# Kernel tuning notes

Measured on AMD Instinct MI355X. Metric: run time of the kernel, lower is better.

Reference implementation:

```python
import math
import jax, jax.numpy as jnp
from jax import lax

D_MODEL = 2048
BATCH = 1
SEQ = 16384
DEPTH = 4
DEC_BATCH = 8
DEC_SEQ = 64
PAST_LEN = 2048

CHUNK = 64
N_MIXERS = 3
ROPE_THETA = 10000.0
EPS = 1e-6

A_HD = 64
A_VD = 2 * A_HD
A_HEADS = D_MODEL // A_VD
A_W = A_HEADS * A_VD
Q_BLOCK = 128

R_DK = 256
R_HEADS = D_MODEL // R_DK
R_DV = 2 * R_DK
R_QK = R_HEADS * R_DK
R_V = R_HEADS * R_DV

M_CHUNK = 128
M_GROUPS = 8
M_W = 2 * D_MODEL
M_GD = M_W // M_GROUPS

N_A = (DEPTH + 2) // 3
N_B = (DEPTH + 1) // 3
N_C = DEPTH // 3


def rms_norm(x, w):
    xf = x.astype(jnp.float32)
    y = xf * lax.rsqrt(jnp.mean(xf * xf, axis=-1, keepdims=True) + EPS)
    return (y * w.astype(jnp.float32)).astype(x.dtype)


def rms_norm_plain(x):
    xf = x.astype(jnp.float32)
    return xf * lax.rsqrt(jnp.mean(xf * xf, axis=-1, keepdims=True) + EPS)


def split_heads(x, heads):
    return x.reshape(x.shape[:-1] + (heads, x.shape[-1] // heads))


def rope(x, pos):
    d = x.shape[-1]
    inv = ROPE_THETA ** (-jnp.arange(0, d, 2, dtype=jnp.float32) / d)
    ang = pos.astype(jnp.float32)[:, None] * inv[None, :]
    cos = jnp.cos(ang)[None, :, None, :]
    sin = jnp.sin(ang)[None, :, None, :]
    xf = x.astype(jnp.float32)
    x1, x2 = xf[..., : d // 2], xf[..., d // 2:]
    return jnp.concatenate([x1 * cos - x2 * sin, x2 * cos + x1 * sin], axis=-1).astype(x.dtype)


def diff_lambda(lq1, lk1, lq2, lk2, lam_init):
    f = lambda a: a.astype(jnp.float32)
    return jnp.exp(jnp.sum(f(lq1) * f(lk1))) - jnp.exp(jnp.sum(f(lq2) * f(lk2))) + lam_init


def diff_project(h, pos, w_in, q_gain, k_gain):
    z = h @ w_in
    q, k, v, g = jnp.split(z, 4, axis=-1)
    q = rope(rms_norm(split_heads(q, 2 * A_HEADS), q_gain), pos)
    k = rope(rms_norm(split_heads(k, 2 * A_HEADS), k_gain), pos)
    v = split_heads(v, A_HEADS)
    return q, k, v, g


def diff_attend(q, k, v, q_pos, k_pos, lam):
    b, t = q.shape[:2]
    s_len = k.shape[1]
    sc = jnp.einsum('bthd,bshd->bhts', q.astype(jnp.float32), k.astype(jnp.float32)) * (A_HD ** -0.5)
    visible = k_pos[None, :] < ((q_pos // CHUNK + 1) * CHUNK)[:, None]
    sc = jnp.where(visible[None, None], sc, -jnp.inf)
    p = jax.nn.softmax(sc, axis=-1).reshape(b, A_HEADS, 2, t, s_len)
    a = p[:, :, 0] - lam * p[:, :, 1]
    return jnp.einsum('bhts,bshe->bthe', a, v.astype(jnp.float32))


def diff_output(o, g, sub_gain, lam_init, w_out):
    o = rms_norm(o, sub_gain) * (1.0 - lam_init)
    o = o.reshape(o.shape[:2] + (A_W,)).astype(g.dtype) * jax.nn.silu(g)
    return o @ w_out


def diff_attn_prompt(h, pos, w_in, w_out, q_gain, k_gain, lam, lam_init, sub_gain):
    q, k, v, g = diff_project(h, pos, w_in, q_gain, k_gain)
    b, s = h.shape[:2]
    nb = s // Q_BLOCK
    qb = jnp.moveaxis(q.reshape(b, nb, Q_BLOCK, 2 * A_HEADS, A_HD), 1, 0)
    pb = pos.reshape(nb, Q_BLOCK)
    o = lax.map(lambda blk: diff_attend(blk[0], k, v, blk[1], pos, lam), (qb, pb))
    o = jnp.moveaxis(o, 0, 1).reshape(b, s, A_HEADS, A_VD)
    return diff_output(o, g, sub_gain, lam_init, w_out), k, v


def diff_attn_sample(h, pos, k_past, v_past, w_in, w_out, q_gain, k_gain, lam, lam_init, sub_gain):
    q, k, v, g = diff_project(h, pos, w_in, q_gain, k_gain)
    k_all = jnp.concatenate([k_past.astype(k.dtype), k], axis=1)
    v_all = jnp.concatenate([v_past.astype(v.dtype), v], axis=1)
    k_pos = jnp.arange(k_all.shape[1], dtype=jnp.int32)
    o = diff_attend(q, k_all, v_all, pos, k_pos, lam)
    return diff_output(o, g, sub_gain, lam_init, w_out), k, v


def ret_log_gamma():
    return jnp.log1p(-(2.0 ** (-5.0 - jnp.arange(R_HEADS, dtype=jnp.float32))))


def ret_project(h, pos, w_in):
    z = h @ w_in
    q, k, v, g = jnp.split(z, [R_QK, 2 * R_QK, 2 * R_QK + R_V], axis=-1)
    q = rope(split_heads(q, R_HEADS), pos)
    k = rope(split_heads(k, R_HEADS), pos) * (R_DK ** -0.5)
    v = split_heads(v, R_HEADS)
    return q, k, v, g


def retention_chunk(state, q, k, v):
    L = q.shape[1]
    lg = ret_log_gamma()
    idx = jnp.arange(L, dtype=jnp.float32)
    diff = idx[:, None] - idx[None, :]
    decay = jnp.where(diff >= 0, jnp.exp(lg[:, None, None] * jnp.maximum(diff, 0.0)), 0.0)
    qf, kf, vf = q.astype(jnp.float32), k.astype(jnp.float32), v.astype(jnp.float32)
    inner = jnp.einsum('bihd,bjhd->bhij', qf, kf) * decay[None]
    o = jnp.einsum('bhij,bjhe->bihe', inner, vf)
    cross_decay = jnp.exp(lg[None, :] * (idx[:, None] + 1.0))
    o = o + jnp.einsum('bihd,bhde->bihe', qf, state) * cross_decay[None, :, :, None]
    k_decay = jnp.exp(lg[:, None] * (L - 1.0 - idx[None, :]))
    new_state = state * jnp.exp(lg * L)[None, :, None, None] + jnp.einsum('bjhd,bjhe,hj->bhde', kf, vf, k_decay)
    return new_state, o


def ret_output(o, g, w_out):
    o = rms_norm_plain(o)
    o = o.reshape(o.shape[:2] + (R_V,)).astype(g.dtype) * jax.nn.silu(g)
    return o @ w_out


def retention_prompt(h, pos, w_in, w_out):
    q, k, v, g = ret_project(h, pos, w_in)
    b, s = h.shape[:2]
    nc = s // CHUNK
    to_chunks = lambda a: jnp.moveaxis(a.reshape((b, nc, CHUNK) + a.shape[2:]), 1, 0)
    s0 = jnp.zeros((b, R_HEADS, R_DK, R_DV), jnp.float32)
    s_fin, o = lax.scan(lambda st, xs: retention_chunk(st, xs[0], xs[1], xs[2]), s0,
                        (to_chunks(q), to_chunks(k), to_chunks(v)))
    o = jnp.moveaxis(o, 0, 1).reshape(b, s, R_HEADS, R_DV)
    return ret_output(o, g, w_out), s_fin


def retention_sample(h, pos, state, w_in, w_out):
    q, k, v, g = ret_project(h, pos, w_in)
    s_new, o = retention_chunk(state.astype(jnp.float32), q, k, v)
    return ret_output(o, g, w_out), s_new


def cmlp_branch(h, w_in, w_out, v_gain, w_s, b_s, chunk_len):
    z = h @ w_in
    u, v, g = jnp.split(z, 3, axis=-1)
    v = rms_norm(jax.nn.gelu(v), v_gain)
    b, s = h.shape[:2]
    nc = s // chunk_len
    vc = v.reshape(b, nc, chunk_len, M_GROUPS, M_GD)
    w = jnp.tril(w_s[:, :chunk_len, :chunk_len])
    mix = jnp.einsum('gij,bcjgd->bcigd', w, vc) + b_s[:, :chunk_len].T[None, None, :, :, None]
    y = jax.nn.gelu(u) * mix.reshape(b, s, M_W).astype(u.dtype) * jax.nn.silu(g)
    return y @ w_out, v


def setup_inputs(seed: int = 0) -> dict:
    key = jax.random.key(seed)
    ks = jax.random.split(key, 24)
    nrm = lambda k, shape, scale: jax.random.normal(k, shape, jnp.float32) * scale
    gain = lambda k, shape: 1.0 + 0.01 * jax.random.normal(k, shape, jnp.float32)
    return {
        "x_prompt": nrm(ks[0], (BATCH, SEQ, D_MODEL), 1.0),
        "x_sample": nrm(ks[1], (DEC_BATCH, DEC_SEQ, D_MODEL), 1.0),
        "cache_k_attn": nrm(ks[2], (N_A, DEC_BATCH, PAST_LEN, 2 * A_HEADS, A_HD), 1.0),
        "cache_v_attn": nrm(ks[3], (N_A, DEC_BATCH, PAST_LEN, A_HEADS, A_VD), 1.0),
        "state_ret": nrm(ks[4], (N_B, DEC_BATCH, R_HEADS, R_DK, R_DV), 0.1),
        "norm_w": gain(ks[5], (DEPTH, D_MODEL)),
        "a_w_in": nrm(ks[6], (N_A, D_MODEL, 4 * A_W), D_MODEL ** -0.5),
        "a_w_out": nrm(ks[7], (N_A, A_W, D_MODEL), A_W ** -0.5),
        "a_q_gain": gain(ks[8], (N_A, A_HD)),
        "a_k_gain": gain(ks[9], (N_A, A_HD)),
        "a_lam_q1": nrm(ks[10], (N_A, A_HD), 0.1),
        "a_lam_k1": nrm(ks[11], (N_A, A_HD), 0.1),
        "a_lam_q2": nrm(ks[12], (N_A, A_HD), 0.1),
        "a_lam_k2": nrm(ks[13], (N_A, A_HD), 0.1),
        "a_sub_gain": gain(ks[14], (N_A, A_VD)),
        "r_w_in": nrm(ks[15], (N_B, D_MODEL, 2 * R_QK + 2 * R_V), D_MODEL ** -0.5),
        "r_w_out": nrm(ks[16], (N_B, R_V, D_MODEL), R_V ** -0.5),
        "c_w_in": nrm(ks[17], (N_C, D_MODEL, 3 * M_W), D_MODEL ** -0.5),
        "c_w_out": nrm(ks[18], (N_C, M_W, D_MODEL), M_W ** -0.5),
        "c_v_gain": gain(ks[19], (N_C, M_W)),
        "c_w_s": nrm(ks[20], (N_C, M_GROUPS, M_CHUNK, M_CHUNK), M_CHUNK ** -0.5),
        "c_b_s": 1.0 + nrm(ks[21], (N_C, M_GROUPS, M_CHUNK), 0.1),
    }


def reference(x_prompt, x_sample, cache_k_attn, cache_v_attn, state_ret, norm_w,
              a_w_in, a_w_out, a_q_gain, a_k_gain, a_lam_q1, a_lam_k1, a_lam_q2, a_lam_k2, a_sub_gain,
              r_w_in, r_w_out, c_w_in, c_w_out, c_v_gain, c_w_s, c_b_s):
    hp, hs = x_prompt, x_sample
    s_len = x_prompt.shape[1]
    dec_len = x_sample.shape[1]
    past = cache_k_attn.shape[2]
    pos_p = jnp.arange(s_len, dtype=jnp.int32)
    pos_s = past + jnp.arange(dec_len, dtype=jnp.int32)

    kp_l, vp_l, ks_l, vs_l = [], [], [], []
    sp_l, ss_l, vm_l = [], [], []
    for i in range(DEPTH):
        kind = i % N_MIXERS
        j = i // N_MIXERS
        np_in = rms_norm(hp, norm_w[i])
        ns_in = rms_norm(hs, norm_w[i])
        if kind == 0:
            lam_init = 0.8 - 0.6 * math.exp(-0.3 * i)
            lam = diff_lambda(a_lam_q1[j], a_lam_k1[j], a_lam_q2[j], a_lam_k2[j], lam_init)
            yp, kp, vp = diff_attn_prompt(np_in, pos_p, a_w_in[j], a_w_out[j], a_q_gain[j], a_k_gain[j],
                                          lam, lam_init, a_sub_gain[j])
            ys, kn, vn = diff_attn_sample(ns_in, pos_s, cache_k_attn[j], cache_v_attn[j], a_w_in[j], a_w_out[j],
                                          a_q_gain[j], a_k_gain[j], lam, lam_init, a_sub_gain[j])
            kp_l.append(kp); vp_l.append(vp); ks_l.append(kn); vs_l.append(vn)
        elif kind == 1:
            yp, st_p = retention_prompt(np_in, pos_p, r_w_in[j], r_w_out[j])
            ys, st_s = retention_sample(ns_in, pos_s, state_ret[j], r_w_in[j], r_w_out[j])
            sp_l.append(st_p); ss_l.append(st_s)
        else:
            yp, _ = cmlp_branch(np_in, c_w_in[j], c_w_out[j], c_v_gain[j], c_w_s[j], c_b_s[j], M_CHUNK)
            ys, v_s = cmlp_branch(ns_in, c_w_in[j], c_w_out[j], c_v_gain[j], c_w_s[j], c_b_s[j], dec_len)
            vm_l.append(v_s)
        hp = hp + yp.astype(hp.dtype)
        hs = hs + ys.astype(hs.dtype)

    return (hp, hs, jnp.stack(kp_l), jnp.stack(vp_l), jnp.stack(ks_l), jnp.stack(vs_l),
            jnp.stack(sp_l), jnp.stack(ss_l), jnp.stack(vm_l))
```

## Files before the change

### kernel.hip

```cpp
#include <hip/hip_runtime.h>
#include <cstdio>
#include <cstdint>

__device__ __forceinline__ int lane_now() { int l; asm volatile("v_mbcnt_lo_u32_b32 %0, -1, 0\n\tv_mbcnt_hi_u32_b32 %0, -1, %0" : "=v"(l)); return l; }
namespace pg8 {
#define PG8_LAS __attribute__((address_space(3)))
typedef unsigned short bf16_t;
typedef short bf16x8 __attribute__((ext_vector_type(8)));
typedef float f32x4 __attribute__((ext_vector_type(4)));
typedef unsigned u32x4 __attribute__((ext_vector_type(4)));
constexpr int BM = 256, BK = 64, HALF = 128, HTB = HALF * BK * 2, STAGE_BYTES = 8 * HTB, NXCD = 8, WGM = 4;

__host__ __device__ __forceinline__ int lds_byte(int r, int c) { const int st = (r >> 4) * 2 + (c >> 5), rr = r & 15, cc = c & 31, ob = rr * 64 + cc * 2; return st * 1024 + (ob ^ (((ob >> 9) & 1) << 5)); }
__host__ __device__ __forceinline__ void stage_rc(int b, int& R, int& C) { const int st = b / 1024, sb = b % 1024, swz = sb ^ (((sb >> 9) & 1) << 5); R = (st >> 1) * 16 + swz / 64; C = (st & 1) * 32 + (swz % 64) / 2; }
__host__ __device__ __forceinline__ int perm32(int rho) { const int n = rho >> 4, i = rho & 15; return 8 * (i >> 2) + 4 * n + (i & 3); }

struct Unit { int pm, pn; const char* a; const char* b; };
struct GemmP { int lda, ldb, nt; };

struct StaticOrder {
    int nM, nN, nwg, G, c; const char* A; const char* B; size_t ta, tb;
    __host__ __device__ void init(int nM_, int nN_, int G_, int c_, const void* A_, const void* B_, int lda, int ldb) { nM = nM_; nN = nN_; nwg = nM * nN; G = G_; c = c_; A = (const char*)A_; B = (const char*)B_; ta = (size_t)BM * lda * 2; tb = (size_t)BM * ldb * 2; }
    __host__ __device__ bool next(int i, Unit& u) const {
        const long L = (long)i * G + c; if (L >= nwg) return false;
// ... 300 lines not shown
}

constexpr int RING_OFF = 0, RING_BYTES = 139264;
constexpr int MISC_OFF = RING_BYTES;
constexpr int LDS_BYTES = 147456;
struct Args { const float* in[N_IN]; float* out; unsigned char* ws; int ph_lo, ph_hi; };
struct Frame {
    LAS unsigned char* lds; int tid, lane, wave, G, bid;
    const float* const* in; float* out; unsigned char* ws;
};

__device__ __forceinline__ void p0_transpose_item(const float* W, int K, int N, bf16* WT, LAS float* scr, int item, int lane, const float* ksc = nullptr) {
    const int nblk = N / 32, kb = item / nblk, nb = item % nblk, k0 = 64 * kb, n0 = 32 * nb;
    float w_[32];
#pragma unroll
    for (int i = 0; i < 32; ++i) w_[i] = NT_LOAD(W + (size_t)(k0 + 2 * i + (lane >> 5)) * N + n0 + (lane & 31));
#pragma unroll
    for (int i = 0; i < 32; ++i) { const int kk = 2 * i + (lane >> 5); scr[kk * 33 + (lane & 31)] = ksc ? w_[i] * ksc[k0 + kk] : w_[i]; }
    LDS_WAIT(); asm volatile("" ::: "memory");
    const int c = lane & 7;
#pragma unroll
    for (int j = 0; j < 4; ++j) { const int n = (lane >> 3) + 8 * j; const LAS float* s = scr + (8 * c) * 33 + n;
        v4u o; o.x = pk2(s[0 * 33], s[1 * 33]); o.y = pk2(s[2 * 33], s[3 * 33]); o.z = pk2(s[4 * 33], s[5 * 33]); o.w = pk2(s[6 * 33], s[7 * 33]);
        *(GAS v4u*)(WT + (size_t)(n0 + n) * K + k0 + 8 * c) = o; }
    LDS_WAIT(); asm volatile("" ::: "memory");
}
__device__ __forceinline__ void transpose_weight(Frame& F, const float* W, int K, int N, bf16* WT) {
    LAS float* scr = (LAS float*)(F.lds + RING_OFF + F.wave * 16384);
    const int gw = F.bid * NWAVES + F.wave, NGW = F.G * NWAVES, nitems = (K / 64) * (N / 32);
    for (int it = gw; it < nitems; it += NGW) p0_transpose_item(W, K, N, WT, scr, it, F.lane);
}
__device__ __forceinline__ void norm_rows(Frame& F, const float* src_p, const float* src_s, const float* w, bf16* XN) {
    const int gw = F.bid * NWAVES + F.wave, NGW = F.G * NWAVES;
    for (int m = gw; m < MT; m += NGW) {
        const float* xrow = (m < MP) ? src_p + (size_t)m * DM : src_s + (size_t)(m - MP) * DM;
        const GAS f32x4* xr = (const GAS f32x4*)xrow + F.lane; const GAS f32x4* wr = (const GAS f32x4*)w + F.lane;
        f32x4 v[8]; float s = 0.f;
#pragma unroll
        for (int j = 0; j < 8; ++j) { v[j] = __builtin_nontemporal_load((const f32x4*)(xrow) + F.lane + 64 * j); s += (v[j].x * v[j].x + v[j].y * v[j].y) + (v[j].z * v[j].z + v[j].w * v[j].w); }
        const float rstd = 1.f / sqrtf(wave_sum(s) * (1.f / DM) + EPS);
        GAS v2u* o8 = (GAS v2u*)(XN + (size_t)m * DM) + F.lane;
#pragma unroll
        for (int j = 0; j < 8; ++j) { const f32x4 g = wr[64 * j]; v2u o; o.x = pk2(v[j].x * rstd * g.x, v[j].y * rstd * g.y); o.y = pk2(v[j].z * rstd * g.z, v[j].w * rstd * g.w); o8[64 * j] = o; }
    }
}
__device__ __forceinline__ void cache_cvt(Frame& F, const float* ck, const float* cv, bf16* KC, bf16* VC) {
    const size_t nvec = (size_t)NB * PAST * DM / 4;
    const size_t gt = (size_t)F.bid * NTHR + F.tid, NG = (size_t)F.G * NTHR;
    for (size_t i = gt; i < 2 * nvec; i += NG) {
        const bool isv = i >= nvec; const size_t e = (isv ? i - nvec : i) * 4;
        const size_t brow = e / DM, col = e % DM, b = brow / PAST, t = brow % PAST;
        const f32x4 x = *(const GAS f32x4*)((isv ? cv : ck) + e);
        v2u o; o.x = pk2(x.x, x.y); o.y = pk2(x.z, x.w);
        *(GAS v2u*)((isv ? VC : KC) + ((b * KCROWS + t) * DM + col)) = o;
    }
}
__device__ __forceinline__ int tw_chunks(int K, int N) { return (K / 64) * (N / 32) / 64; }
__device__ __forceinline__ void tw_run(Frame& F, const float* W, int K, int N, bf16* WT, int c, const float* ksc = nullptr) {
    LAS float* scr = (LAS float*)(F.lds + RING_OFF + F.wave * 16384);
#pragma unroll 1
    for (int i = 0; i < 8; ++i) p0_transpose_item(W, K, N, WT, scr, c * 64 + F.wave * 8 + i, F.lane, ksc);
}
constexpr int CC_CHUNKS = 2 * (NB * PAST * DM / 4) / 8192;
__device__ __forceinline__ void cc_run(Frame& F, const float* ck, const float* cv, bf16* KC, bf16* VC, int c) {
    const bool isv = c >= CC_CHUNKS / 2; const int brow0 = (isv ? c - CC_CHUNKS / 2 : c) * 16, b = brow0 / PAST, t0 = brow0 % PAST;
    const float* src = (isv ? cv : ck) + (size_t)brow0 * DM + F.tid * 4;
    bf16* dst = (isv ? VC : KC) + ((size_t)b * KCROWS + t0) * DM + F.tid * 4;
    f32x4 x[16];
#pragma unroll
    for (int k = 0; k < 16; ++k) x[k] = NT_LOAD((const f32x4*)(src + (size_t)k * DM));
#pragma unroll
    for (int k = 0; k < 16; ++k) { v2u o; o.x = pk2(x[k].x, x[k].y); o.y = pk2(x[k].z, x[k].w); *(GAS v2u*)(dst + (size_t)k * DM) = o; }
// ... 217 lines not shown
    bf16x8 kf[8];
#pragma unroll
    for (int j = 0; j < 8; ++j) kf[j] = *(const __attribute__((address_space(3))) bf16x8*)(kp0 + (j >> 1) * 2048 + (j & 1) * 512);
    int ks_cur = 0  , vs_prev = 2  ;
#define DA_TOP(t) \
        DA_WAIT_BAR(4);                                          \
        const int ks_next = (ks_cur == 2) ? 0 : ks_cur + 1, vs_cur = (vs_prev == 2) ? 0 : vs_prev + 1, vs_next = (vs_cur == 2) ? 0 : vs_cur + 1; \
        DmaJob dj; { const int tk_ = ((t) + 3) < NT ? ((t) + 3) : NT - 1, tv_ = ((t) + 1) < NT ? ((t) + 1) : NT - 1; dj.kp = ksrc + (long)tk_ * 64 * DM; dj.vp = vsrc + (long)tv_ * 64 * DM; \
          dj.kd0 = (unsigned)__builtin_amdgcn_readfirstlane(kdst + ks_cur * KSLOT); dj.kd1 = dj.kd0 + 8192u; dj.vd0 = (unsigned)__builtin_amdgcn_readfirstlane(vdst + vs_next * VSLOT); dj.vd1 = dj.vd0 + 8192u; }     \
        const lds_cptr kpn = kp0 + ks_next * KSLOT; const lds_cptr vp = vp0 + vs_prev * VSLOT; (void)kpn; (void)vp
#define DA_ROT() do { ks_cur = ks_next; vs_prev = vs_cur; } while (0)
    f32x16 pA0 = f32x16{}, pA1 = f32x16{}, pB0 = f32x16{}, pB1 = f32x16{};
#define DA_IDLE() do { dma_piece(dj, 0); dma_piece(dj, 1); dma_piece(dj, 2); dma_piece(dj, 3); } while (0)
    if (wid >= 4) __builtin_amdgcn_s_setprio(1);
    int t = 0;
    const bool odd = ((wt - 1) & 1) != 0;
    { DA_TOP(0); if (wt > 0) { if (odd) step2<true, false>(kpn, vp, qr, kf, o, pw, l_reg, dj, pB0, pB1, pA0, pA1); else step2<true, false>(kpn, vp, qr, kf, o, pw, l_reg, dj, pA0, pA1, pB0, pB1); } else DA_IDLE(); DA_ROT(); }
    t = 1;
    if (wt > 0 && odd) { DA_TOP(t); step2<true, true>(kpn, vp, qr, kf, o, pw, l_reg, dj, pA0, pA1, pB0, pB1); DA_ROT(); ++t; }
    for (; t + 1 < wt; t += 2) {
        { DA_TOP(t);     step2<true, true>(kpn, vp, qr, kf, o, pw, l_reg, dj, pB0, pB1, pA0, pA1); DA_ROT(); }
        { DA_TOP(t + 1); step2<true, true>(kpn, vp, qr, kf, o, pw, l_reg, dj, pA0, pA1, pB0, pB1); DA_ROT(); }
    }
    if (wt > 0) { DA_TOP(t); step2<false, true>(kpn, vp, qr, kf, o, pw, l_reg, dj, pB0, pB1, pA0, pA1); DA_ROT(); ++t; }
    for (; t <= NT; ++t) { DA_TOP(t); DA_IDLE(); DA_ROT(); }
#undef DA_IDLE
#undef DA_TOP
#undef DA_ROT
    __builtin_amdgcn_s_setprio(0);
    { auto rr = __builtin_amdgcn_permlane32_swap(__float_as_uint(l_reg), __float_as_uint(l_reg), false, false); l_reg = __uint_as_float(rr[0]) + __uint_as_float(rr[1]); }
    if (hi == 0) wsf[r32] = l_reg;
    DA_WAIT_BAR(0);
    if (has_next) unit_prologue(nxt, lds0, lane, wid, qr);
    float rli[16];
#pragma unroll
    for (int r = 0; r < 16; ++r) { const float lq = wsf[crow(r, hi)]; rli[r] = (s == 0 ? 1.f : -lam) / lq; }
    int le = lane; asm volatile("" : "+v"(le));
    const int r32e = le & 31, hie = le >> 5;
    float* xch = (float*)(shm + 65536 + g * XCHB);
    if (s == 1 && wt > 0) {
#pragma unroll
        for (int db = 0; db < 4; ++db)
#pragma unroll
            for (int r = 0; r < 16; ++r) xch[(db * 16 + r) * 64 + le] = o[db][r] * rli[r];
    }
    asm volatile("s_waitcnt lgkmcnt(0)\n\ts_barrier" ::: "memory");
    if (s == 0 && wt > 0) {
#pragma unroll
        for (int db = 0; db < 4; ++db)
#pragma unroll
            for (int r = 0; r < 16; ++r) o[db][r] = o[db][r] * rli[r] + xch[(db * 16 + r) * 64 + le];
        asm volatile("s_waitcnt lgkmcnt(0)" ::: "memory");
#pragma unroll
        for (int db = 0; db < 4; ++db)
#pragma unroll
            for (int r = 0; r < 16; ++r) xch[crow(r, hie) * STP + 32 * db + r32e] = o[db][r];
        asm volatile("s_waitcnt lgkmcnt(0)" ::: "memory");
        const int row = le >> 1, half = le & 1;
        float v[64]; float ss = 0.f;
#pragma unroll
        for (int k = 0; k < 16; ++k) { const f32x4 x = *(const f32x4*)(xch + row * STP + half * 64 + 4 * k); v[4 * k] = x.x; v[4 * k + 1] = x.y; v[4 * k + 2] = x.z; v[4 * k + 3] = x.w; ss += (x.x * x.x + x.y * x.y) + (x.z * x.z + x.w * x.w); }
        ss += __shfl_xor(ss, 1);
        const float sc = one_m_li / sqrtf(ss * (1.f / 128.f) + EPS);
        const bf16* gp = u.G + (long)(32 * g + row) * DM + half * 64; bf16* op = u.AO + (long)(32 * g + row) * DM + half * 64; const float* sg = sub_gain + half * 64;
#pragma unroll
        for (int k = 0; k < 8; ++k) { const v4u g4 = *(const v4u*)(gp + 8 * k); const f32x4 ga = *(const f32x4*)(sg + 8 * k), gb = *(const f32x4*)(sg + 8 * k + 4);
            const float gg[8] = {bflo(g4.x), bfhi(g4.x), bflo(g4.y), bfhi(g4.y), bflo(g4.z), bfhi(g4.z), bflo(g4.w), bfhi(g4.w)};
            const float gn[8] = {ga.x, ga.y, ga.z, ga.w, gb.x, gb.y, gb.z, gb.w}; float y[8];
#pragma unroll
            for (int e = 0; e < 8; ++e) y[e] = v[8 * k + e] * sc * gn[e] * silu_f(gg[e]);
            v4u w; w.x = pk2(y[0], y[1]); w.y = pk2(y[2], y[3]); w.z = pk2(y[4], y[5]); w.w = pk2(y[6], y[7]);
            *(v4u*)(op + 8 * k) = w; }
    }
#undef DA_DMA_K
#undef DA_DMA_V
}
}
template <int VAR = 0>
__device__ __forceinline__ void attn_fast(Frame& F, const bf16* Qs, const bf16* KP, const bf16* VP, const bf16* KC, const bf16* VC, const bf16* GA  , bf16* AO,
                                          float lam, float one_m_li, const float* sub_gain, int dma0 = 0) {
    const int NU = 2048 + 16 * NB;
    const bool xcd = (F.G == 256);
#define ATTN_GET(i_, u_, ok_) do { int qb = 0, h = 0, b = -1; ok_ = true; \
        if (xcd) { const int x = F.bid & 7, r = F.bid >> 3; \
            if ((i_) < 8) { h = x + 8 * ((i_) >> 2); const int rr = ((i_) == 0) ? (r ^ 8) : r; qb = 127 - (((i_) & 3) * 32 + (((i_) & 1) ? 31 - rr : rr)); } \
            else if ((i_) == 8 && (r & 8) == 0) { const int sb = (r & 7) + ((r >> 4) << 3); h = x + 8 * (sb >> 3); b = sb & 7; } \
            else ok_ = false; \
        } else { const int idx = (i_) * F.G + (((i_) & 1) ? F.G - 1 - F.bid : F.bid); if (idx >= NU) ok_ = false; \
            else if (idx < 2048) { qb = 127 - (idx >> 4); h = idx & 15; } else { const int j = idx - 2048; b = j >> 4; h = j & 15; } } \
        u_.dma0 = 0; \
        if (ok_) { if (b < 0) { const long row0 = 128L * qb; \
            u_.Q = Qs + row0 * DM + h * 128; u_.K = KP + h * 128; u_.V = VP + h * 128; u_.G = GA + row0 * DM + h * 128; u_.AO = AO + row0 * DM + h * 128; u_.NT = 2 * qb + 2; u_.full = 1; } \
          else { const long row0 = MP + 64L * b; \
            u_.Q = Qs + row0 * DM + h * 128; u_.K = KC + (long)b * KCROWS * DM + h * 128; u_.V = VC + (long)b * KCROWS * DM + h * 128; u_.G = GA + row0 * DM + h * 128; u_.AO = AO + row0 * DM + h * 128; u_.NT = KCROWS / 64; u_.full = 0; } } } while (0)
    dattn::Unit u, nx; bool have; ATTN_GET(0, u, have);
    dattn::bf16x8 qr[4]; bool pre = false;
    float* wsf_base = (float*)((char*)F.lds + MISC_OFF + 1024);
    for (int i = 0; have; ++i) {
        bool hn; ATTN_GET(i + 1, nx, hn);
// ... 145 lines not shown
            for (int k = 0; k < 8; ++k) S[k] = (S[k] + x[k]) * g256;
            v4u w; w.x = pk2(S[0], S[1]); w.y = pk2(S[2], S[3]); w.z = pk2(S[4], S[5]); w.w = pk2(S[6], S[7]);
            *(v4u*)sj = w;
        }
        { const v4u kv = *(const v4u*)(KVX + ((size_t)h * 512 + dv) * 256 + dk0);
          const float x[8] = {bflo(kv.x), bfhi(kv.x), bflo(kv.y), bfhi(kv.y), bflo(kv.z), bfhi(kv.z), bflo(kv.w), bfhi(kv.w)};
#pragma unroll
          for (int k = 0; k < 8; ++k) NT_STORE((S[k] + x[k]) * g256, osp + ((size_t)h * 256 + dk0 + k) * 512 + dv); }
    }
    for (int c = gt; c < NB * 8 * 512 * 32; c += F.G * NTHR) {
        const int dv = c & 511, dk0 = ((c >> 9) & 31) * 8, h = (c >> 14) & 7, b = c >> 17; const float g64 = exp2f(64.f * ret_lg2(h));
        const float* si = state_in + (((size_t)b * 8 + h) * 256 + dk0) * 512 + dv; float* so = oss + (((size_t)b * 8 + h) * 256 + dk0) * 512 + dv;
        const v4u kv = *(const v4u*)(KVX + ((size_t)((1 + b) * 8 + h) * 512 + dv) * 256 + dk0);
        const float x[8] = {bflo(kv.x), bfhi(kv.x), bflo(kv.y), bfhi(kv.y), bflo(kv.z), bfhi(kv.z), bflo(kv.w), bfhi(kv.w)}; float s0[8];
#pragma unroll
        for (int k = 0; k < 8; ++k) s0[k] = NT_LOAD(si + (size_t)k * 512);
        v4u w; w.x = pk2(s0[0], s0[1]); w.y = pk2(s0[2], s0[3]); w.z = pk2(s0[4], s0[5]); w.w = pk2(s0[6], s0[7]);
        *(v4u*)(VS + ((size_t)((64 + b) * 8 + h) * 512 + dv) * 512 + 256 + dk0) = w;
#pragma unroll
        for (int k = 0; k < 8; ++k) NT_STORE((s0[k] + x[k]) * g64, so + (size_t)k * 512);
    }
}
__device__ __forceinline__ void ret_zero_pad(Frame& F, bf16* VS, bf16* KT) {
    const size_t gt = (size_t)F.bid * NTHR + F.tid, NG = (size_t)F.G * NTHR, n = (size_t)NB * 8 * 512 * 24, n2 = (size_t)NB * 8 * 256 * 24;
    for (size_t i = gt; i < n; i += NG) { const size_t rowi = i / 24, c = i % 24; *(v4u*)(VS + ((size_t)64 * 8 * 512 + rowi) * 512 + 64 + c * 8) = (v4u){0u, 0u, 0u, 0u}; }
    for (size_t i = gt; i < n2; i += NG) { const size_t rowi = i / 24, c = i % 24; *(v4u*)(KT + ((size_t)64 * 8 * 256 + rowi) * 256 + 64 + c * 8) = (v4u){0u, 0u, 0u, 0u}; }
}
__device__ __forceinline__ void ret_table(Frame& F, float* tab) {
    const size_t gt = (size_t)F.bid * NTHR + F.tid, NG = (size_t)F.G * NTHR;
    for (size_t e = gt; e < (size_t)MP * 128; e += NG) { float c, s; rope_cs((int)(e >> 7), (int)(e & 127), 128, c, s); tab[2 * e] = c; tab[2 * e + 1] = s; }
}
__device__ __forceinline__ void r_out(Frame& F, bf16* O, const bf16* RG) {
    const int gw = F.bid * NWAVES + F.wave, NGW = F.G * NWAVES, lane = F.lane;
    for (int it = gw; it < MT * 8; it += NGW) {
        const int row = it >> 3, h = it & 7; const size_t off = (size_t)row * 4096 + h * 512 + lane * 8;
        const v4u o4 = *(const v4u*)(O + off), g4 = NT_LOAD((const v4u*)(RG + off));
        float o[8] = {bflo(o4.x), bfhi(o4.x), bflo(o4.y), bfhi(o4.y), bflo(o4.z), bfhi(o4.z), bflo(o4.w), bfhi(o4.w)};
        const float g[8] = {bflo(g4.x), bfhi(g4.x), bflo(g4.y), bfhi(g4.y), bflo(g4.z), bfhi(g4.z), bflo(g4.w), bfhi(g4.w)};
        float ss = 0.f;
#pragma unroll
        for (int k = 0; k < 8; ++k) ss += o[k] * o[k];
        const float rstd = 1.f / sqrtf(wave_sum(ss) * (1.f / 512.f) + EPS);
#pragma unroll
        for (int k = 0; k < 8; ++k) o[k] = o[k] * rstd * silu_f(g[k]);
        v4u w; w.x = pk2(o[0], o[1]); w.y = pk2(o[2], o[3]); w.z = pk2(o[4], o[5]); w.w = pk2(o[6], o[7]);
        *(v4u*)(O + off) = w;
    }
}
struct EpiCIn {
    static constexpr int BMODE = 0;
    pg8::bf16_t* GU; pg8::bf16_t* GVT; pg8::bf16_t* SG; pg8::bf16_t* GVS; float* SSQ; const float* ssq;
    __device__ __forceinline__ void operator()(const pg8::f32x4 (&acc)[2][2][4][2], const pg8::Unit& u, int wr, int wc, int fr, int fq) const {
        { const int l_ = lane_now(); fr = l_ & 15; fq = l_ >> 4; }
        const int pn = u.pn, pm = u.pm, typ = pn >> 4, pt = pn & 15; float rs[2][4]; row_rstd(ssq, pm, wr, fr, fq, rs);
#pragma unroll
        for (int ai = 0; ai < 2; ++ai)
#pragma unroll
            for (int m = 0; m < 4; ++m) {
                const int i = ai * 128 + wr * 64 + m * 16 + fr; const size_t row = (size_t)pm * 256 + i; float ss = 0.f;
#pragma unroll
                for (int bj = 0; bj < 2; ++bj)
#pragma unroll
                    for (int n = 0; n < 2; ++n) { const int c = pt * 256 + bj * 128 + wc * 32 + n * 16 + 4 * fq; const pg8::f32x4 x = acc[ai][bj][m][n] * rs[ai][m]; float y[4];
                        if (typ == 2) {
#pragma unroll
                            for (int e = 0; e < 4; ++e) y[e] = silu_f(x[e]);
                            v2u w; w.x = pk2(y[0], y[1]); w.y = pk2(y[2], y[3]); *(v2u*)(SG + row * 4096 + c) = w;
                        } else {
#pragma unroll
                            for (int e = 0; e < 4; ++e) y[e] = gelu_tanh_f(x[e]);
                            v2u w; w.x = pk2(y[0], y[1]); w.y = pk2(y[2], y[3]);
                            if (typ == 0) *(v2u*)(GU + row * 4096 + c) = w;
                            else { ss += (y[0] * y[0] + y[1] * y[1]) + (y[2] * y[2] + y[3] * y[3]);
                                pg8::bf16_t* t = GVT + ((size_t)pm * 4096 + c) * 256 + i;
                                t[0] = (pg8::bf16_t)(w.x & 0xffffu); t[256] = (pg8::bf16_t)(w.x >> 16); t[512] = (pg8::bf16_t)(w.y & 0xffffu); t[768] = (pg8::bf16_t)(w.y >> 16);
                                if (pm >= 64) *(v2u*)(GVS + (row - MP) * 4096 + c) = w; } } }
                if (typ == 1) { ss += __shfl_xor(ss, 16); ss += __shfl_xor(ss, 32); if (fq == 0) SSQ[row * 64 + pt * 4 + wc] = ss; }
                if (m & 1) asm volatile("" ::: "memory");
            }
    }
};
__device__ __forceinline__ void c_prep(Frame& F, const float* SSQ, const float* wsin, const float* vgain, const bf16* GVS, bf16* Wm, float* ovm) {
    LAS float* rs = (LAS float*)(F.lds + RING_OFF);
    const int tid = F.tid;
    for (int it = F.bid; it < 66 * 8; it += F.G) {
        const int J = it >> 3, g = it & 7;
        __syncthreads();
        if (tid < 256) { const float* p = SSQ + ((size_t)J * 256 + tid) * 64; float s = 0.f;
#pragma unroll
            for (int k = 0; k < 16; ++k) { const f32x4 x = *(const f32x4*)(p + 4 * k); s += (x.x + x.y) + (x.z + x.w); }
            rs[tid] = 1.f / sqrtf(s * (1.f / 4096.f) + EPS); }
        __syncthreads();
        bf16* wm = Wm + (size_t)(J * 8 + g) * 65536; const int sh = J < 64 ? 7 : 6, cm = (1 << sh) - 1;
        for (int e8 = tid; e8 < 8192; e8 += NTHR) { const int i = e8 >> 5, j0 = (e8 & 31) * 8, il = i & cm, jl0 = j0 & cm; float y[8];
            if ((i >> sh) == (j0 >> sh) && jl0 <= il) { const float* wr_ = wsin + ((size_t)g * 128 + il) * 128 + jl0; const f32x4 a = *(const f32x4*)wr_, b = *(const f32x4*)(wr_ + 4);
                const float wv[8] = {a.x, a.y, a.z, a.w, b.x, b.y, b.z, b.w};
#pragma unroll
                for (int k = 0; k < 8; ++k) y[k] = (jl0 + k <= il) ? wv[k] * rs[j0 + k] : 0.f;
            } else {
#pragma unroll
                for (int k = 0; k < 8; ++k) y[k] = 0.f; }
            v4u w; w.x = pk2(y[0], y[1]); w.y = pk2(y[2], y[3]); w.z = pk2(y[4], y[5]); w.w = pk2(y[6], y[7]);
            *(v4u*)(wm + i * 256 + j0) = w; }
    }
    const int gw = F.bid * NWAVES + F.wave, NGW = F.G * NWAVES, lane = F.lane;
    for (int r = gw; r < MS; r += NGW) {
        const float rstd = 1.f / sqrtf(wave_sum(SSQ[((size_t)MP + r) * 64 + lane]) * (1.f / 4096.f) + EPS);
#pragma unroll
        for (int k = 0; k < 8; ++k) { const int col = k * 512 + lane * 8; const v4u v4 = *(const v4u*)(GVS + (size_t)r * 4096 + col);
            const f32x4 ga = *(const f32x4*)(vgain + col), gb = *(const f32x4*)(vgain + col + 4);
            float* o = ovm + (size_t)r * 4096 + col;
            *(f32x4*)o = (f32x4){bflo(v4.x) * rstd * ga.x, bfhi(v4.x) * rstd * ga.y, bflo(v4.y) * rstd * ga.z, bfhi(v4.y) * rstd * ga.w};
            *(f32x4*)(o + 4) = (f32x4){bflo(v4.z) * rstd * gb.x, bfhi(v4.z) * rstd * gb.y, bflo(v4.w) * rstd * gb.z, bfhi(v4.w) * rstd * gb.w}; }
    }
}
struct CMixOrder {
    int G, c; const char* Wm; const char* GVT;
    __device__ __forceinline__ bool next(int i, pg8::Unit& u) const { const int L = i * G + c; if (L >= 66 * 16) return false; const int J = L >> 4, nt = L & 15;
        u.pm = J; u.pn = nt; u.a = Wm + ((size_t)(J * 8 + (nt >> 1)) * 65536) * 2; u.b = GVT + (((size_t)J * 4096 + nt * 256) * 256) * 2; return true; }
    __device__ __forceinline__ void a_ready(const pg8::Unit&) const {}
    __device__ __forceinline__ void done(const pg8::Unit&) const {}
};
struct EpiCMix {
    static constexpr int BMODE = 1;
    pg8::bf16_t* GU; const pg8::bf16_t* SG; const float* vgain; const float* bs;
    __device__ __forceinline__ void operator()(const pg8::f32x4 (&acc)[2][2][4][2], const pg8::Unit& u, int wr, int wc, int fr, int fq) const {
        { const int l_ = lane_now(); fr = l_ & 15; fq = l_ >> 4; }
        const int J = u.pm, nt = u.pn, g = nt >> 1, cm = J < 64 ? 127 : 63;
#pragma unroll
        for (int bj = 0; bj < 2; ++bj) { const int c0 = nt * 256 + bj * 128 + wc * 32 + 8 * fq; const f32x4 ga = *(const f32x4*)(vgain + c0), gb = *(const f32x4*)(vgain + c0 + 4);
            const float gn[8] = {ga.x, ga.y, ga.z, ga.w, gb.x, gb.y, gb.z, gb.w};
#pragma unroll
            for (int ai = 0; ai < 2; ++ai)
#pragma unroll
                for (int m = 0; m < 4; ++m) { const int i = ai * 128 + wr * 64 + m * 16 + fr; const size_t off = ((size_t)J * 256 + i) * 4096 + c0; const float b = bs[g * 128 + (i & cm)];
                    const v4u u4 = *(const v4u*)(GU + off), s4 = NT_LOAD((const v4u*)(SG + off)); const pg8::f32x4 v0 = acc[ai][bj][m][0], v1 = acc[ai][bj][m][1];
// ... 4 lines not shown
                    for (int k = 0; k < 8; ++k) y[k] = uu[k] * (mx[k] * gn[k] + b) * sg[k];
                    v4u w; w.x = pk2(y[0], y[1]); w.y = pk2(y[2], y[3]); w.z = pk2(y[4], y[5]); w.w = pk2(y[6], y[7]);
                    *(v4u*)(GU + off) = w; } }
    }
};
__device__ __forceinline__ float diff_lambda(const float* q1, const float* k1, const float* q2, const float* k2, float lam_init) {
    float a = 0.f, b = 0.f;
    for (int i = 0; i < 64; ++i) { a += q1[i] * k1[i]; b += q2[i] * k2[i]; }
    return expf(a) - expf(b) + lam_init;
}

constexpr int N_PHASES = 21;
__global__ void __launch_bounds__(NTHR, 2) mega(Args args) {
    extern __shared__ __attribute__((aligned(16))) unsigned char lds[];
    Frame F;
    F.lds = (LAS unsigned char*)lds; F.tid = threadIdx.x; F.lane = F.tid & 63; F.wave = __builtin_amdgcn_readfirstlane(F.tid >> 6); F.G = gridDim.x; F.bid = blockIdx.x;
    F.in = args.in; F.out = args.out; F.ws = args.ws;
    unsigned char* ws = args.ws; float* out = args.out;
    bf16* W_AIN[2] = {(bf16*)(ws + WS_WAIN0), (bf16*)(ws + WS_WAIN1)}; bf16* W_AOUT[2] = {(bf16*)(ws + WS_WAOUT0), (bf16*)(ws + WS_WAOUT1)};
    bf16* W_RIN = (bf16*)(ws + WS_WRIN); bf16* W_ROUT = (bf16*)(ws + WS_WROUT); bf16* W_CIN = (bf16*)(ws + WS_WCIN); bf16* W_COUT = (bf16*)(ws + WS_WCOUT);
    bf16* XN0 = (bf16*)(ws + WS_XN0); bf16* HB = (bf16*)(ws + WS_HB); float* SSQ2 = (float*)(ws + WS_SSQ2);
    bf16* Qs = (bf16*)(ws + WS_QS); bf16* KP = (bf16*)(ws + WS_KP); bf16* VP = (bf16*)(ws + WS_VP); bf16* KC = (bf16*)(ws + WS_KC); bf16* VC = (bf16*)(ws + WS_VC); bf16* AO_A = (bf16*)(ws + WS_AOA);
    bf16* KT = (bf16*)(ws + WS_KT); bf16* RG = (bf16*)(ws + WS_RG); bf16* QP = (bf16*)(ws + WS_QP); bf16* KN = (bf16*)(ws + WS_KN); bf16* VS = (bf16*)(ws + WS_VS); bf16* ORET = (bf16*)(ws + WS_ORET);
    bf16* GU = (bf16*)(ws + WS_GU); bf16* SG = (bf16*)(ws + WS_SG); bf16* GVT = (bf16*)(ws + WS_GVT); bf16* WM = (bf16*)(ws + WS_WM); float* SSQ = (float*)(ws + WS_SSQ); bf16* GVS = (bf16*)(ws + WS_GVS); float* TABR = (float*)(ws + WS_TABR); bf16* KVX = (bf16*)(ws + WS_KVX); float* TABA = (float*)(ws + WS_TABA); bf16* GA = (bf16*)(ws + WS_GA);
    const int lo = args.ph_lo, hi = args.ph_hi;
    volatile LAS unsigned* MISC = (volatile LAS unsigned*)(F.lds + MISC_OFF);
    for (int u = F.tid; u < (LDS_BYTES - MISC_OFF) / 4; u += NTHR) ((LAS unsigned*)(F.lds + MISC_OFF))[u] = 0u;
    __syncthreads();
    XcdBarrier bar = xcd_barrier_post((unsigned*)(ws + WS_CTL) + 4096, MISC + 8);
#define IN(k) (lo <= (k) && (k) < hi)
#define PH_ENTER() do { int t_ = F.wave * 64 + lane_now(); F.tid = t_; F.lane = t_ & 63; } while (0)
    volatile LAS int* DRW = (volatile LAS int*)(F.lds + MISC_OFF + 64);
    unsigned* DCTR = (unsigned*)(ws + WS_CTL) + 8192;
#define DRAIN(ph, total, BODY) do { PH_ENTER(); for (;;) { __syncthreads(); if (F.tid == 0) DRW[0] = (int)atomicAdd(DCTR + 64 * (ph), 1u); __syncthreads(); const int c_ = DRW[0]; if (c_ >= (total)) break; BODY } } while (0)
#define SEAM(k) do { if (IN(k) && IN((k) + 1)) xcd_barrier(bar, F.wave == 0 && lane_now() == 0); } while (0)

#define GEMM_STORE(Aptr, Wptr, NN, KK, Optr) do { pg8::GemmP g{KK, KK, (KK) / 64}; pg8::StaticOrder S; S.init(MT / 256, (NN) / 256, F.G, F.bid, Aptr, Wptr, KK, KK); pg8::EpiStoreBf16 E{(pg8::bf16_t*)(Optr), NN}; \
        pg8::gemm_phase<pg8::EpiStoreBf16, pg8::StaticOrder>(F.lds + RING_OFF, g, S, E, F.tid); } while (0)
#define GEMM_RESIDB(MODE_, Aptr, Wptr, KK) do { pg8::GemmP g{KK, KK, (KK) / 64}; pg8::StaticOrder S; S.init(MT / 256, DM / 256, F.G, F.bid, Aptr, Wptr, KK, KK); \
        pg8::EpiResidB<MODE_> E{args.in[I_XP], args.in[I_XS], (pg8::bf16_t*)HB, out, SSQ2}; pg8::gemm_phase<pg8::EpiResidB<MODE_>, pg8::StaticOrder>(F.lds + RING_OFF, g, S, E, F.tid); } while (0)

    PH_ENTER(); if (IN(0)) {
        transpose_weight(F, args.in[I_AWIN], 2048, 8192, W_AIN[0]); attn_table(F, TABA);
        norm_rows(F, args.in[I_XP], args.in[I_XS], args.in[I_NW], XN0);
    }
    SEAM(0);
#define GEMM_AIN(Aptr, Wptr, J_, SSQP) do { pg8::GemmP g{2048, 2048, 32}; pg8::StaticOrder S; S.init(MT / 256, 32, F.G, F.bid, Aptr, Wptr, 2048, 2048); \
        EpiAIn E{Qs, KP, VP, KC, VC, GA, out + O_KP + (size_t)(J_) * MP * DM, out + O_VP + (size_t)(J_) * MP * DM, out + O_KS + (size_t)(J_) * MS * DM, out + O_VS + (size_t)(J_) * MS * DM, TABA, args.in[I_AQG] + 64 * (J_), args.in[I_AKG] + 64 * (J_), SSQP}; \
        pg8::gemm_phase<EpiAIn, pg8::StaticOrder>(F.lds + RING_OFF, g, S, E, F.tid); } while (0)
    PH_ENTER(); if (IN(1)) { GEMM_AIN(XN0, W_AIN[0], 0, (const float*)nullptr);
        const int n0 = CC_CHUNKS, n1 = n0 + tw_chunks(2048, 2048), n2 = n1 + TR_CHUNKS;
        DRAIN(1, n2, if (c_ < n0) cc_run(F, args.in[I_CK], args.in[I_CV], KC, VC, c_); else if (c_ < n1) tw_run(F, args.in[I_AWOUT], 2048, 2048, W_AOUT[0], c_ - n0); else tr_run(F, TABR, c_ - n1);); }
    SEAM(1);
    PH_ENTER(); if (IN(3)) { const float li = 0.8f - 0.6f * expf(-0.3f * 0.f); const float lam = diff_lambda(args.in[I_LQ1], args.in[I_LK1], args.in[I_LQ2], args.in[I_LK2], li);
        attn_fast(F, Qs, KP, VP, KC, VC, GA, AO_A, lam, 1.f - li, args.in[I_ASG]); }
    SEAM(3);
    PH_ENTER(); if (IN(4)) { GEMM_RESIDB(0, AO_A, W_AOUT[0], 2048);
        const int n0 = tw_chunks(2048, 12288), n1 = n0 + tw_chunks(4096, 2048);
        DRAIN(4, n1, if (c_ < n0) tw_run(F, args.in[I_RWIN], 2048, 12288, W_RIN, c_, args.in[I_NW] + DM); else tw_run(F, args.in[I_RWOUT], 4096, 2048, W_ROUT, c_ - n0);); }
    if (IN(4) && IN(6)) xcd_barrier(bar, F.wave == 0 && lane_now() == 0);
    PH_ENTER(); if (IN(6)) { ret_zero_pad(F, VS, KT);
        PH_ENTER(); pg8::GemmP g{2048, 2048, 32}; pg8::StaticOrder S; S.init(MT / 256, 48, F.G, F.bid, HB, W_RIN, 2048, 2048); EpiRet E{QP, KN, KT, VS, RG, TABR, SSQ2};
        pg8::gemm_phase<EpiRet, pg8::StaticOrder>(F.lds + RING_OFF, g, S, E, F.tid); }
    SEAM(6);
    PH_ENTER(); if (IN(7)) { { pg8::GemmP g{4096, 2048, 4}; RetQKOrder S{F.G, F.bid, (const char*)QP, (const char*)KN}; EpiRetQK E{QP}; pg8::gemm_phase<EpiRetQK, RetQKOrder>(F.lds + RING_OFF, g, S, E, F.tid); }
        PH_ENTER(); { pg8::GemmP g{512, 256, 4}; RetKVOrder S{F.G, F.bid, (const char*)VS, (const char*)KT}; EpiRetKV E{VS, KVX}; pg8::gemm_phase<EpiRetKV, RetKVOrder>(F.lds + RING_OFF, g, S, E, F.tid); }
        xcd_barrier(bar, F.wave == 0 && lane_now() == 0);
// ... 52 lines not shown
```

Before: 8.033 ms.

## Prefetch loads across norm, gate, retention-out, mask build and drain ticket paths

Software-prefetches the next row in norm_rows and hoists the gate and sub-gain loads in the diff-attn epilogue above the reciprocal/exchange work. It also batches three items per iteration in r_out, batches four weight loads in the spatial-mask build, and fetches the next drain ticket before running the current work item. All of these aim to hide global-memory and atomic latency behind independent work, at the cost of more registers per thread. The drain change also claims one extra ticket per block, which is harmless because the counter only ever runs past total.

```diff
diff --git a/kernel.hip b/kernel.hip
--- a/kernel.hip
+++ b/kernel.hip
@@ -356,12 +356,21 @@
 }
 __device__ __forceinline__ void norm_rows(Frame& F, const float* src_p, const float* src_s, const float* w, bf16* XN) {
     const int gw = F.bid * NWAVES + F.wave, NGW = F.G * NWAVES;
+    const GAS f32x4* wr = (const GAS f32x4*)w + F.lane;
+    f32x4 nx[8];
+    if (gw < MT) { const float* xrow = (gw < MP) ? src_p + (size_t)gw * DM : src_s + (size_t)(gw - MP) * DM;
+#pragma unroll
+        for (int j = 0; j < 8; ++j) nx[j] = __builtin_nontemporal_load((const f32x4*)(xrow) + F.lane + 64 * j); }
     for (int m = gw; m < MT; m += NGW) {
-        const float* xrow = (m < MP) ? src_p + (size_t)m * DM : src_s + (size_t)(m - MP) * DM;
-        const GAS f32x4* xr = (const GAS f32x4*)xrow + F.lane; const GAS f32x4* wr = (const GAS f32x4*)w + F.lane;
         f32x4 v[8]; float s = 0.f;
 #pragma unroll
-        for (int j = 0; j < 8; ++j) { v[j] = __builtin_nontemporal_load((const f32x4*)(xrow) + F.lane + 64 * j); s += (v[j].x * v[j].x + v[j].y * v[j].y) + (v[j].z * v[j].z + v[j].w * v[j].w); }
+        for (int j = 0; j < 8; ++j) v[j] = nx[j];
+        const int m2 = m + NGW;
+        if (m2 < MT) { const float* xrow = (m2 < MP) ? src_p + (size_t)m2 * DM : src_s + (size_t)(m2 - MP) * DM;
+#pragma unroll
+            for (int j = 0; j < 8; ++j) nx[j] = __builtin_nontemporal_load((const f32x4*)(xrow) + F.lane + 64 * j); }
+#pragma unroll
+        for (int j = 0; j < 8; ++j) s += (v[j].x * v[j].x + v[j].y * v[j].y) + (v[j].z * v[j].z + v[j].w * v[j].w);
         const float rstd = 1.f / sqrtf(wave_sum(s) * (1.f / DM) + EPS);
         GAS v2u* o8 = (GAS v2u*)(XN + (size_t)m * DM) + F.lane;
 #pragma unroll
@@ -645,11 +654,15 @@
     if (hi == 0) wsf[r32] = l_reg;
     DA_WAIT_BAR(0);
     if (has_next) unit_prologue(nxt, lds0, lane, wid, qr);
-    float rli[16];
-#pragma unroll
-    for (int r = 0; r < 16; ++r) { const float lq = wsf[crow(r, hi)]; rli[r] = (s == 0 ? 1.f : -lam) / lq; }
     int le = lane; asm volatile("" : "+v"(le));
     const int r32e = le & 31, hie = le >> 5;
+    v4u g4r[8]; f32x4 sga[8], sgb[8];
+    if (s == 0 && wt > 0) { const bf16* gp_ = u.G + (long)(32 * g + (le >> 1)) * DM + (le & 1) * 64; const float* sg_ = sub_gain + (le & 1) * 64;
+#pragma unroll
+        for (int k = 0; k < 8; ++k) { g4r[k] = *(const v4u*)(gp_ + 8 * k); sga[k] = *(const f32x4*)(sg_ + 8 * k); sgb[k] = *(const f32x4*)(sg_ + 8 * k + 4); } }
+    float rli[16];
+#pragma unroll
+    for (int r = 0; r < 16; ++r) { const float lq = wsf[crow(r, hi)]; rli[r] = (s == 0 ? 1.f : -lam) / lq; }
     float* xch = (float*)(shm + 65536 + g * XCHB);
     if (s == 1 && wt > 0) {
 #pragma unroll
@@ -675,9 +688,9 @@
         for (int k = 0; k < 16; ++k) { const f32x4 x = *(const f32x4*)(xch + row * STP + half * 64 + 4 * k); v[4 * k] = x.x; v[4 * k + 1] = x.y; v[4 * k + 2] = x.z; v[4 * k + 3] = x.w; ss += (x.x * x.x + x.y * x.y) + (x.z * x.z + x.w * x.w); }
         ss += __shfl_xor(ss, 1);
         const float sc = one_m_li / sqrtf(ss * (1.f / 128.f) + EPS);
-        const bf16* gp = u.G + (long)(32 * g + row) * DM + half * 64; bf16* op = u.AO + (long)(32 * g + row) * DM + half * 64; const float* sg = sub_gain + half * 64;
-#pragma unroll
-        for (int k = 0; k < 8; ++k) { const v4u g4 = *(const v4u*)(gp + 8 * k); const f32x4 ga = *(const f32x4*)(sg + 8 * k), gb = *(const f32x4*)(sg + 8 * k + 4);
+        bf16* op = u.AO + (long)(32 * g + row) * DM + half * 64;
+#pragma unroll
+        for (int k = 0; k < 8; ++k) { const v4u g4 = g4r[k]; const f32x4 ga = sga[k], gb = sgb[k];
             const float gg[8] = {bflo(g4.x), bfhi(g4.x), bflo(g4.y), bfhi(g4.y), bflo(g4.z), bfhi(g4.z), bflo(g4.w), bfhi(g4.w)};
             const float gn[8] = {ga.x, ga.y, ga.z, ga.w, gb.x, gb.y, gb.z, gb.w}; float y[8];
 #pragma unroll
@@ -889,19 +902,25 @@
 }
 __device__ __forceinline__ void r_out(Frame& F, bf16* O, const bf16* RG) {
     const int gw = F.bid * NWAVES + F.wave, NGW = F.G * NWAVES, lane = F.lane;
-    for (int it = gw; it < MT * 8; it += NGW) {
-        const int row = it >> 3, h = it & 7; const size_t off = (size_t)row * 4096 + h * 512 + lane * 8;
-        const v4u o4 = *(const v4u*)(O + off), g4 = NT_LOAD((const v4u*)(RG + off));
-        float o[8] = {bflo(o4.x), bfhi(o4.x), bflo(o4.y), bfhi(o4.y), bflo(o4.z), bfhi(o4.z), bflo(o4.w), bfhi(o4.w)};
-        const float g[8] = {bflo(g4.x), bfhi(g4.x), bflo(g4.y), bfhi(g4.y), bflo(g4.z), bfhi(g4.z), bflo(g4.w), bfhi(g4.w)};
-        float ss = 0.f;
-#pragma unroll
-        for (int k = 0; k < 8; ++k) ss += o[k] * o[k];
-        const float rstd = 1.f / sqrtf(wave_sum(ss) * (1.f / 512.f) + EPS);
-#pragma unroll
-        for (int k = 0; k < 8; ++k) o[k] = o[k] * rstd * silu_f(g[k]);
-        v4u w; w.x = pk2(o[0], o[1]); w.y = pk2(o[2], o[3]); w.z = pk2(o[4], o[5]); w.w = pk2(o[6], o[7]);
-        *(v4u*)(O + off) = w;
+    constexpr int U = 3;
+    for (int it0 = gw; it0 < MT * 8; it0 += U * NGW) {
+        v4u o4[U], g4[U]; size_t off[U]; bool ok[U];
+#pragma unroll
+        for (int j = 0; j < U; ++j) { const int it = it0 + j * NGW; ok[j] = it < MT * 8; const int itc = ok[j] ? it : gw; off[j] = (size_t)(itc >> 3) * 4096 + (itc & 7) * 512 + lane * 8;
+            o4[j] = *(const v4u*)(O + off[j]); g4[j] = NT_LOAD((const v4u*)(RG + off[j])); }
+#pragma unroll
+        for (int j = 0; j < U; ++j) {
+            float o[8] = {bflo(o4[j].x), bfhi(o4[j].x), bflo(o4[j].y), bfhi(o4[j].y), bflo(o4[j].z), bfhi(o4[j].z), bflo(o4[j].w), bfhi(o4[j].w)};
+            const float g[8] = {bflo(g4[j].x), bfhi(g4[j].x), bflo(g4[j].y), bfhi(g4[j].y), bflo(g4[j].z), bfhi(g4[j].z), bflo(g4[j].w), bfhi(g4[j].w)};
+            float ss = 0.f;
+#pragma unroll
+            for (int k = 0; k < 8; ++k) ss += o[k] * o[k];
+            const float rstd = 1.f / sqrtf(wave_sum(ss) * (1.f / 512.f) + EPS);
+#pragma unroll
+            for (int k = 0; k < 8; ++k) o[k] = o[k] * rstd * silu_f(g[k]);
+            v4u w; w.x = pk2(o[0], o[1]); w.y = pk2(o[2], o[3]); w.z = pk2(o[4], o[5]); w.w = pk2(o[6], o[7]);
+            if (ok[j]) *(v4u*)(O + off[j]) = w;
+        }
     }
 }
 struct EpiCIn {
@@ -949,16 +968,18 @@
             rs[tid] = 1.f / sqrtf(s * (1.f / 4096.f) + EPS); }
         __syncthreads();
         bf16* wm = Wm + (size_t)(J * 8 + g) * 65536; const int sh = J < 64 ? 7 : 6, cm = (1 << sh) - 1;
-        for (int e8 = tid; e8 < 8192; e8 += NTHR) { const int i = e8 >> 5, j0 = (e8 & 31) * 8, il = i & cm, jl0 = j0 & cm; float y[8];
-            if ((i >> sh) == (j0 >> sh) && jl0 <= il) { const float* wr_ = wsin + ((size_t)g * 128 + il) * 128 + jl0; const f32x4 a = *(const f32x4*)wr_, b = *(const f32x4*)(wr_ + 4);
-                const float wv[8] = {a.x, a.y, a.z, a.w, b.x, b.y, b.z, b.w};
-#pragma unroll
-                for (int k = 0; k < 8; ++k) y[k] = (jl0 + k <= il) ? wv[k] * rs[j0 + k] : 0.f;
-            } else {
-#pragma unroll
-                for (int k = 0; k < 8; ++k) y[k] = 0.f; }
-            v4u w; w.x = pk2(y[0], y[1]); w.y = pk2(y[2], y[3]); w.z = pk2(y[4], y[5]); w.w = pk2(y[6], y[7]);
-            *(v4u*)(wm + i * 256 + j0) = w; }
+        for (int eb = tid; eb < 8192; eb += 4 * NTHR) {
+            f32x4 wa[4], wb[4];
+#pragma unroll
+            for (int q = 0; q < 4; ++q) { const int e8 = eb + q * NTHR, i = e8 >> 5, j0 = (e8 & 31) * 8, il = i & cm, jl0 = j0 & cm; const bool on = (i >> sh) == (j0 >> sh) && jl0 <= il;
+                const float* wr_ = wsin + ((size_t)g * 128 + (on ? il : 0)) * 128 + (on ? jl0 : 0); wa[q] = *(const f32x4*)wr_; wb[q] = *(const f32x4*)(wr_ + 4); }
+#pragma unroll
+            for (int q = 0; q < 4; ++q) { const int e8 = eb + q * NTHR, i = e8 >> 5, j0 = (e8 & 31) * 8, il = i & cm, jl0 = j0 & cm; const bool on = (i >> sh) == (j0 >> sh) && jl0 <= il; float y[8];
+                const float wv[8] = {wa[q].x, wa[q].y, wa[q].z, wa[q].w, wb[q].x, wb[q].y, wb[q].z, wb[q].w};
+#pragma unroll
+                for (int k = 0; k < 8; ++k) y[k] = (on && jl0 + k <= il) ? wv[k] * rs[j0 + k] : 0.f;
+                v4u w; w.x = pk2(y[0], y[1]); w.y = pk2(y[2], y[3]); w.z = pk2(y[4], y[5]); w.w = pk2(y[6], y[7]);
+                *(v4u*)(wm + i * 256 + j0) = w; } }
     }
     const int gw = F.bid * NWAVES + F.wave, NGW = F.G * NWAVES, lane = F.lane;
     for (int r = gw; r < MS; r += NGW) {
@@ -1029,7 +1050,9 @@
 #define PH_ENTER() do { int t_ = F.wave * 64 + lane_now(); F.tid = t_; F.lane = t_ & 63; } while (0)
     volatile LAS int* DRW = (volatile LAS int*)(F.lds + MISC_OFF + 64);
     unsigned* DCTR = (unsigned*)(ws + WS_CTL) + 8192;
-#define DRAIN(ph, total, BODY) do { PH_ENTER(); for (;;) { __syncthreads(); if (F.tid == 0) DRW[0] = (int)atomicAdd(DCTR + 64 * (ph), 1u); __syncthreads(); const int c_ = DRW[0]; if (c_ >= (total)) break; BODY } } while (0)
+#define DRAIN(ph, total, BODY) do { PH_ENTER(); unsigned tk_ = 0u; if (F.tid == 0) tk_ = atomicAdd(DCTR + 64 * (ph), 1u); for (;;) { __syncthreads(); if (F.tid == 0) DRW[0] = (int)tk_; __syncthreads(); const int c_ = DRW[0]; if (c_ >= (total)) break; \
+        if (F.tid == 0) tk_ = atomicAdd(DCTR + 64 * (ph), 1u);     \
+        BODY } } while (0)
 #define SEAM(k) do { if (IN(k) && IN((k) + 1)) xcd_barrier(bar, F.wave == 0 && lane_now() == 0); } while (0)
 
 #define GEMM_STORE(Aptr, Wptr, NN, KK, Optr) do { pg8::GemmP g{KK, KK, (KK) / 64}; pg8::StaticOrder S; S.init(MT / 256, (NN) / 256, F.G, F.bid, Aptr, Wptr, KK, KK); pg8::EpiStoreBf16 E{(pg8::bf16_t*)(Optr), NN}; \
```

New measurement: 8.006 ms. No clear change (-0.3%).
